# Kernel optimization log

Hardware: AMD Instinct MI355X
Metric: run time of the kernel (lower is better)

Reference implementation:

```python
"""One inference step (DEPTH layers) of a hybrid decoder with parallel head groups.

Each layer (shared residual stream, sandwich RMSNorm around every sub-layer):
  h = x + 1/2 * postnorm(SwiGLU_1(prenorm(x)))                 # macaron half-step FFN
  n = prenorm(h);  [b_a | c_a | h_a | u | v] = n @ W_in       # ONE combined input projection
    group A (short gated conv, 8 channel groups x 64):  y_a = b_a * causal_dwconv3(c_a * h_a)
    group B (chunked gMLP spatial gating, 8 heads x 64): y_b = u * (tril(W_s[h]) @ rmsnorm(v) + b_s[h])
                                                          over 128-position chunks
  h = h + postnorm(concat(rmsnorm(y_a), rmsnorm(y_b)) @ W_out)  # ONE output projection
  h = h + 1/2 * postnorm(SwiGLU_2(prenorm(h)))
  h = h + norm(sigmoid(h @ W_pg) * (p[i] @ W_pp))              # per-layer input embedding

Inputs:
  x_prompt (BATCH, SEQ, D_MODEL), x_sample (DEC_BATCH, DEC_SEQ, D_MODEL)
  p_prompt (DEPTH, BATCH, SEQ, PLE_DIM), p_sample (DEPTH, DEC_BATCH, DEC_SEQ, PLE_DIM)
  state_conv (DEPTH, DEC_BATCH, CONV_K-1, CONV_DIM): last 2 conv-input rows (c_a*h_a) of each running sequence
  weights stacked with a leading DEPTH axis.
The chunk mixer needs no state input: PAST_LEN is a multiple of CHUNK, so the sample tokens begin a new chunk.

Output tuple:
  y_prompt           (BATCH, SEQ, D_MODEL)
  y_sample           (DEC_BATCH, DEC_SEQ, D_MODEL)
  new_conv_prompt    (DEPTH, BATCH, CONV_K-1, CONV_DIM)
  new_conv_sample    (DEPTH, DEC_BATCH, CONV_K-1, CONV_DIM)
  chunk_v_prompt     (DEPTH, BATCH, n_cur(SEQ), HEADS_B, HEAD_DIM_B)        normalised v rows of the current chunk
  chunk_v_sample     (DEPTH, DEC_BATCH, n_cur(DEC_SEQ), HEADS_B, HEAD_DIM_B)
  with n_cur(L) = ((L - 1) % CHUNK) + 1.
"""
import jax, jax.numpy as jnp
from jax import lax

D_MODEL = 1024
BATCH = 8
SEQ = 2048
DEPTH = 1
DEC_BATCH = 128
DEC_SEQ = 8

MIX_WIDTH = D_MODEL
CONV_DIM = MIX_WIDTH // 2
CONV_K = 3
HEADS_B = 8
HEAD_DIM_B = (MIX_WIDTH - CONV_DIM) // HEADS_B
CHUNK_DIM = HEADS_B * HEAD_DIM_B
CHUNK = 128
D_FF = ((8 * D_MODEL // 3 + 127) // 128) * 128
PLE_DIM = 256
IN_COLS = 3 * CONV_DIM + 2 * CHUNK_DIM
EPS = 1e-6


def rmsnorm(x, g):
    xf = x.astype(jnp.float32)
    y = xf * lax.rsqrt(jnp.mean(xf * xf, axis=-1, keepdims=True) + EPS)
    return (y * g.astype(jnp.float32)).astype(x.dtype)


def swiglu(x, w_gate, w_up, w_down):
    return (jax.nn.silu(x @ w_gate) * (x @ w_up)) @ w_down


def causal_dwconv(prev, z, w):
    L = z.shape[1]
    full = jnp.concatenate([prev, z], axis=1)
    y = sum(w[k] * full[:, k:k + L] for k in range(CONV_K))
    return y, full[:, full.shape[1] - (CONV_K - 1):]


def chunk_spatial_mix(v, w_s, b_s):
    B, L, H, D = v.shape
    n_chunks = -(-L // CHUNK)
    pad = n_chunks * CHUNK - L
    vp = jnp.pad(v, ((0, 0), (0, pad), (0, 0), (0, 0))).reshape(B, n_chunks, CHUNK, H, D)
    causal = jnp.tril(jnp.ones((CHUNK, CHUNK), dtype=bool))
    wm = jnp.where(causal[None], w_s, jnp.zeros_like(w_s))
    out = jnp.einsum('hts,bcshd->bcthd', wm, vp) + b_s.T[None, None, :, :, None]
    return out.reshape(B, n_chunks * CHUNK, H, D)[:, :L]


def layer(x, p_emb, conv_prev,
          ffn1_pre_g, ffn1_post_g, ffn1_w_gate, ffn1_w_up, ffn1_w_down,
          mix_pre_g, mix_post_g, w_in, conv_w, v_norm_g, w_s, b_s, out_g_a, out_g_b, w_out,
          ffn2_pre_g, ffn2_post_g, ffn2_w_gate, ffn2_w_up, ffn2_w_down,
          ple_w_gate, ple_w_proj, ple_post_g):
    B, L, _ = x.shape
    h = x + 0.5 * rmsnorm(swiglu(rmsnorm(x, ffn1_pre_g), ffn1_w_gate, ffn1_w_up, ffn1_w_down), ffn1_post_g)
    n = rmsnorm(h, mix_pre_g)
    proj = n @ w_in
    o = 0
    b_a = proj[..., o:o + CONV_DIM]; o += CONV_DIM
    c_a = proj[..., o:o + CONV_DIM]; o += CONV_DIM
    h_a = proj[..., o:o + CONV_DIM]; o += CONV_DIM
    u = proj[..., o:o + CHUNK_DIM]; o += CHUNK_DIM
    v = proj[..., o:o + CHUNK_DIM]
    conv_out, new_conv = causal_dwconv(conv_prev, c_a * h_a, conv_w)
    y_a = b_a * conv_out
    v_n = rmsnorm(v.reshape(B, L, HEADS_B, HEAD_DIM_B), v_norm_g)
    mixed = chunk_spatial_mix(v_n, w_s, b_s)
    y_b = (u.reshape(B, L, HEADS_B, HEAD_DIM_B) * mixed).reshape(B, L, CHUNK_DIM)
    n_cur = ((L - 1) % CHUNK) + 1
    v_cur = v_n[:, L - n_cur:]
    y = jnp.concatenate([rmsnorm(y_a, out_g_a), rmsnorm(y_b, out_g_b)], axis=-1) @ w_out
    h = h + rmsnorm(y, mix_post_g)
    h = h + 0.5 * rmsnorm(swiglu(rmsnorm(h, ffn2_pre_g), ffn2_w_gate, ffn2_w_up, ffn2_w_down), ffn2_post_g)
    gate = jax.nn.sigmoid(h @ ple_w_gate)
    h = h + rmsnorm(gate * (p_emb @ ple_w_proj), ple_post_g)
    return h, new_conv, v_cur


def setup_inputs(seed: int = 0) -> dict:
    key = jax.random.key(seed)
    ks = iter(jax.random.split(key, 40))
    f32 = jnp.float32

    def nrm(shape, scale):
        return jax.random.normal(next(ks), shape, f32) * scale

    def gain(shape):
        return 1.0 + 0.05 * jax.random.normal(next(ks), shape, f32)

    d = {}
    d["x_prompt"] = nrm((BATCH, SEQ, D_MODEL), 1.0)
    d["x_sample"] = nrm((DEC_BATCH, DEC_SEQ, D_MODEL), 1.0)
    d["p_prompt"] = nrm((DEPTH, BATCH, SEQ, PLE_DIM), 1.0)
    d["p_sample"] = nrm((DEPTH, DEC_BATCH, DEC_SEQ, PLE_DIM), 1.0)
    d["state_conv"] = nrm((DEPTH, DEC_BATCH, CONV_K - 1, CONV_DIM), 1.0)
    d["ffn1_pre_g"] = gain((DEPTH, D_MODEL))
    d["ffn1_post_g"] = gain((DEPTH, D_MODEL))
    d["ffn1_w_gate"] = nrm((DEPTH, D_MODEL, D_FF), D_MODEL ** -0.5)
    d["ffn1_w_up"] = nrm((DEPTH, D_MODEL, D_FF), D_MODEL ** -0.5)
    d["ffn1_w_down"] = nrm((DEPTH, D_FF, D_MODEL), D_FF ** -0.5)
    d["mix_pre_g"] = gain((DEPTH, D_MODEL))
    d["mix_post_g"] = gain((DEPTH, D_MODEL))
    d["w_in"] = nrm((DEPTH, D_MODEL, IN_COLS), D_MODEL ** -0.5)
    d["conv_w"] = nrm((DEPTH, CONV_K, CONV_DIM), CONV_K ** -0.5)
    d["v_norm_g"] = gain((DEPTH, HEADS_B, HEAD_DIM_B))
    d["w_s"] = nrm((DEPTH, HEADS_B, CHUNK, CHUNK), CHUNK ** -0.5)
    d["b_s"] = 1.0 + nrm((DEPTH, HEADS_B, CHUNK), 0.1)
    d["out_g_a"] = gain((DEPTH, CONV_DIM))
    d["out_g_b"] = gain((DEPTH, CHUNK_DIM))
    d["w_out"] = nrm((DEPTH, MIX_WIDTH, D_MODEL), MIX_WIDTH ** -0.5)
    d["ffn2_pre_g"] = gain((DEPTH, D_MODEL))
    d["ffn2_post_g"] = gain((DEPTH, D_MODEL))
    d["ffn2_w_gate"] = nrm((DEPTH, D_MODEL, D_FF), D_MODEL ** -0.5)
    d["ffn2_w_up"] = nrm((DEPTH, D_MODEL, D_FF), D_MODEL ** -0.5)
    d["ffn2_w_down"] = nrm((DEPTH, D_FF, D_MODEL), D_FF ** -0.5)
    d["ple_w_gate"] = nrm((DEPTH, D_MODEL, D_MODEL), D_MODEL ** -0.5)
    d["ple_w_proj"] = nrm((DEPTH, PLE_DIM, D_MODEL), PLE_DIM ** -0.5)
    d["ple_post_g"] = gain((DEPTH, D_MODEL))
    return d


def reference(x_prompt, x_sample, p_prompt, p_sample, state_conv,
              ffn1_pre_g, ffn1_post_g, ffn1_w_gate, ffn1_w_up, ffn1_w_down,
              mix_pre_g, mix_post_g, w_in, conv_w, v_norm_g, w_s, b_s, out_g_a, out_g_b, w_out,
              ffn2_pre_g, ffn2_post_g, ffn2_w_gate, ffn2_w_up, ffn2_w_down,
              ple_w_gate, ple_w_proj, ple_post_g):
    hp, hs = x_prompt, x_sample
    conv_p_list, conv_s_list, vp_list, vs_list = [], [], [], []
    for i in range(DEPTH):
        w = (ffn1_pre_g[i], ffn1_post_g[i], ffn1_w_gate[i], ffn1_w_up[i], ffn1_w_down[i],
             mix_pre_g[i], mix_post_g[i], w_in[i], conv_w[i], v_norm_g[i], w_s[i], b_s[i],
             out_g_a[i], out_g_b[i], w_out[i],
             ffn2_pre_g[i], ffn2_post_g[i], ffn2_w_gate[i], ffn2_w_up[i], ffn2_w_down[i],
             ple_w_gate[i], ple_w_proj[i], ple_post_g[i])
        zeros_prev = jnp.zeros((hp.shape[0], CONV_K - 1, CONV_DIM), hp.dtype)
        hp, conv_p, v_p = layer(hp, p_prompt[i], zeros_prev, *w)
        hs, conv_s, v_s = layer(hs, p_sample[i], state_conv[i].astype(hs.dtype), *w)
        conv_p_list.append(conv_p)
        conv_s_list.append(conv_s)
        vp_list.append(v_p)
        vs_list.append(v_s)
    new_conv_prompt = jnp.stack(conv_p_list)
    new_conv_sample = jnp.stack(conv_s_list)
    chunk_v_prompt = jnp.stack(vp_list)
    chunk_v_sample = jnp.stack(vs_list)
    return (hp, hs, new_conv_prompt, new_conv_sample, chunk_v_prompt, chunk_v_sample)
```

## Files before the change

### kernel.hip

```cpp
#include <hip/hip_runtime.h>
#include <hip/hip_cooperative_groups.h>
#include <cstdio>
#include <cstdint>
namespace cg = cooperative_groups;
namespace pg8 {
#define PG8_LAS __attribute__((address_space(3)))
typedef unsigned short bf16_t;
typedef short bf16x8 __attribute__((ext_vector_type(8)));
typedef float f32x4 __attribute__((ext_vector_type(4)));
typedef unsigned u32x4 __attribute__((ext_vector_type(4)));
constexpr int BM = 256, BK = 64, HALF = 128, HTB = HALF * BK * 2  , STAGE_BYTES = 8 * HTB, NXCD = 8, WGM = 8;

__host__ __device__ __forceinline__ int lds_byte(int r, int c) { const int st = (r >> 4) * 2 + (c >> 5), rr = r & 15, cc = c & 31, ob = rr * 64 + cc * 2; return st * 1024 + (ob ^ (((ob >> 9) & 1) << 5)); }
__host__ __device__ __forceinline__ void stage_rc(int b, int& R, int& C) { const int st = b / 1024, sb = b % 1024, swz = sb ^ (((sb >> 9) & 1) << 5); R = (st >> 1) * 16 + swz / 64; C = (st & 1) * 32 + (swz % 64) / 2; }
__host__ __device__ __forceinline__ int perm32(int rho) { const int n = rho >> 4, i = rho & 15; return 8 * (i >> 2) + 4 * n + (i & 3); }

struct Unit { int pm, pn; };
struct Gemm { const bf16_t* A; const bf16_t* Bt; int M, N, K; };

struct StaticOrder {
    int nM, nN, nwg, G, c;
    __host__ __device__ void init(int M, int N, int G_, int c_) { nM = M / BM; nN = N / BM; nwg = nM * nN; G = G_; c = c_; }
    __host__ __device__ bool next(int i, Unit& u) const {
        const long L = (long)i * G + c; if (L >= nwg) return false;
        int wgid = (int)L; { const int q = nwg / NXCD, r = nwg % NXCD, xcd = wgid % NXCD, off = wgid / NXCD; wgid = (xcd < r ? xcd * (q + 1) : r * (q + 1) + (xcd - r) * q) + off; }
        const int nig = WGM * nN, gid = wgid / nig, fm = gid * WGM, gsz = (nM - fm) < WGM ? (nM - fm) : WGM;
        u.pm = fm + ((wgid % nig) % gsz); u.pn = (wgid % nig) / gsz; return true;
    }
    __device__ __forceinline__ void a_ready(const Unit&) const {}
    __device__ __forceinline__ void done(const Unit&) const {}
};
typedef unsigned u32x2 __attribute__((ext_vector_type(2)));

__device__ __forceinline__ unsigned cvt_pk_bf16(float lo, float hi) { unsigned r; asm("v_cvt_pk_bf16_f32 %0, %1, %2" : "=v"(r) : "v"(lo), "v"(hi)); return r; }
__device__ __forceinline__ float sigmoid_f(float x) { return __builtin_amdgcn_rcpf(1.0f + __builtin_amdgcn_exp2f(x * -1.44269504089f)); }

struct EpiF32 {
    static constexpr bool PERM = false, AFTER_DRAIN = false;
    float* C; int ldc;
    __device__ __forceinline__ void operator()(const f32x4 (&acc)[2][2][4][2], const Unit& u, int wr, int wc, int fr, int fq) const {
        const int row0 = u.pm * BM + wr * 64 + fr, col0 = u.pn * BM + wc * 32 + 4 * fq;
#pragma unroll
        for (int ai = 0; ai < 2; ++ai)
#pragma unroll
            for (int m = 0; m < 4; ++m) { float* rowp = C + (size_t)(row0 + ai * HALF + m * 16) * ldc + col0;
#pragma unroll
                for (int bj = 0; bj < 2; ++bj)
#pragma unroll
                    for (int n = 0; n < 2; ++n) *(f32x4*)(rowp + bj * HALF + n * 16) = acc[ai][bj][m][n]; }
    }
};
struct EpiPle {
    static constexpr bool PERM = false, AFTER_DRAIN = false;
    float* C; const float* P; int ldc;
    __device__ __forceinline__ void operator()(const f32x4 (&acc)[2][2][4][2], const Unit& u, int wr, int wc, int fr, int fq) const {
        const int row0 = u.pm * BM + wr * 64 + fr, col0 = u.pn * BM + wc * 32 + 4 * fq;
#pragma unroll
        for (int ai = 0; ai < 2; ++ai)
#pragma unroll
            for (int m = 0; m < 4; ++m) { const size_t off = (size_t)(row0 + ai * HALF + m * 16) * ldc + col0;
#pragma unroll
                for (int bj = 0; bj < 2; ++bj)
#pragma unroll
                    for (int n = 0; n < 2; ++n) { const f32x4 p = *(const f32x4*)(P + off + bj * HALF + n * 16); const f32x4 a = acc[ai][bj][m][n];
                        f32x4 o; o.x = sigmoid_f(a.x) * p.x; o.y = sigmoid_f(a.y) * p.y; o.z = sigmoid_f(a.z) * p.z; o.w = sigmoid_f(a.w) * p.w;
                        *(f32x4*)(C + off + bj * HALF + n * 16) = o; } }
    }
};
struct EpiBf16 {
    static constexpr bool PERM = true, AFTER_DRAIN = false;
    bf16_t* O; int ldc;
    __device__ __forceinline__ void operator()(const f32x4 (&acc)[2][2][4][2], const Unit& u, int wr, int wc, int fr, int fq) const {
        const int row0 = u.pm * BM + wr * 64 + fr, col0 = u.pn * BM + wc * 32 + 8 * fq;
#pragma unroll
        for (int ai = 0; ai < 2; ++ai)
#pragma unroll
            for (int m = 0; m < 4; ++m) { bf16_t* rowp = O + (size_t)(row0 + ai * HALF + m * 16) * ldc + col0;
#pragma unroll
                for (int bj = 0; bj < 2; ++bj) { const f32x4 v0 = acc[ai][bj][m][0], v1 = acc[ai][bj][m][1];
                    u32x4 w; w.x = cvt_pk_bf16(v0[0], v0[1]); w.y = cvt_pk_bf16(v0[2], v0[3]); w.z = cvt_pk_bf16(v1[0], v1[1]); w.w = cvt_pk_bf16(v1[2], v1[3]);
                    *(u32x4*)(rowp + bj * HALF) = w; } }
    }
};
struct EpiSwiglu {
    static constexpr bool PERM = true, AFTER_DRAIN = false;
    bf16_t* O; int ldc;
    __device__ __forceinline__ void operator()(const f32x4 (&acc)[2][2][4][2], const Unit& u, int wr, int wc, int fr, int fq) const {
        const int row0 = u.pm * BM + wr * 64 + fr, col0 = u.pn * HALF + wc * 32 + 8 * fq;
#pragma unroll
        for (int ai = 0; ai < 2; ++ai)
#pragma unroll
            for (int m = 0; m < 4; ++m) { bf16_t* rowp = O + (size_t)(row0 + ai * HALF + m * 16) * ldc + col0;
                const f32x4 g0 = acc[ai][0][m][0], g1 = acc[ai][0][m][1], u0 = acc[ai][1][m][0], u1 = acc[ai][1][m][1];
                f32x4 v0, v1;
#pragma unroll
                for (int j = 0; j < 4; ++j) { v0[j] = g0[j] * sigmoid_f(g0[j]) * u0[j]; v1[j] = g1[j] * sigmoid_f(g1[j]) * u1[j]; }
                u32x4 w; w.x = cvt_pk_bf16(v0[0], v0[1]); w.y = cvt_pk_bf16(v0[2], v0[3]); w.z = cvt_pk_bf16(v1[0], v1[1]); w.w = cvt_pk_bf16(v1[2], v1[3]);
                *(u32x4*)rowp = w; }
    }
};

template <class Epi, class Sched, bool ALIGN_EPI = false, bool SP2 = false>
__device__ __forceinline__ void gemm_phase(PG8_LAS unsigned char* lds, const Gemm g, const Sched& S, const Epi& E) {
    const int tid = threadIdx.x, wid = __builtin_amdgcn_readfirstlane(tid >> 6), lane = tid & 63, wr = wid >> 2, wc = wid & 3, fr = lane & 15, fq = lane >> 4;
    const int K = g.K, nt = K / BK;
    unsigned voffA[2], voffB[2];
#pragma unroll
    for (int i = 0; i < 2; ++i) { int R, C; stage_rc(tid * 16 + i * 8192, R, C); const int Rb = Epi::PERM ? ((R & ~31) + perm32(R & 31)) : R;
        voffA[i] = (unsigned)(R * K + C) * 2u; voffB[i] = (unsigned)(Rb * K + C) * 2u; }
    const size_t kstep = (size_t)(BK * 2);
    const size_t hstep = (size_t)HALF * K * 2;
    const size_t tstep = 2 * hstep;
    const unsigned ldsw = (unsigned)wid * 1024u;
    const int aoff = lds_byte(wr * 64 + fr, fq * 8), boff = lds_byte(wc * 32 + fr, fq * 8);
#define PG8_SA(b, h) (((b) * 2 + (h)) * HTB)
#define PG8_SB(b, h) ((4 + (b) * 2 + (h)) * HTB)
#define PG8_STAGE(bufoff, gbase, voff) do { _Pragma("unroll") for (int _i = 0; _i < 2; ++_i) \
        __builtin_amdgcn_global_load_lds((const unsigned*)((const char*)(gbase) + (voff)[_i]), (PG8_LAS unsigned*)(lds + (bufoff) + ldsw + _i * 8192), 16, 0, 0); } while (0)
#define PG8_LDA(dst, b, h) do { _Pragma("unroll") for (int m = 0; m < 4; ++m) _Pragma("unroll") for (int k = 0; k < 2; ++k) dst[m][k] = *(const PG8_LAS bf16x8*)(lds + PG8_SA(b, h) + aoff + m * 2048 + k * 1024); } while (0)
#define PG8_LDB(dst, b, h) do { _Pragma("unroll") for (int n = 0; n < 2; ++n) _Pragma("unroll") for (int k = 0; k < 2; ++k) dst[n][k] = *(const PG8_LAS bf16x8*)(lds + PG8_SB(b, h) + boff + n * 2048 + k * 1024); } while (0)
#define PG8_MMA(ai, bj, At, Bt) do { __builtin_amdgcn_s_setprio(1); _Pragma("unroll") for (int m = 0; m < 4; ++m) _Pragma("unroll") for (int n = 0; n < 2; ++n) _Pragma("unroll") for (int k = 0; k < 2; ++k) \
        acc[ai][bj][m][n] = __builtin_amdgcn_mfma_f32_16x16x32_bf16(Bt[n][k], At[m][k], acc[ai][bj][m][n], 0, 0, 0); __builtin_amdgcn_s_setprio(0); } while (0)
#define PG8_WAIT_V(n) asm volatile("s_waitcnt vmcnt(" #n ")" ::: "memory")
#define PG8_WAIT_L(n) asm volatile("s_waitcnt lgkmcnt(" #n ")" ::: "memory")
#define PG8_BAR __builtin_amdgcn_s_barrier()
#define PG8_SCHED __builtin_amdgcn_sched_barrier(0)
    Unit cur, nxt; int ui = 0;
    if (!S.next(0, cur)) return;
    f32x4 acc[2][2][4][2];
#pragma unroll
    for (int a = 0; a < 2; ++a)
#pragma unroll
        for (int b = 0; b < 2; ++b)
#pragma unroll
            for (int m = 0; m < 4; ++m)
#pragma unroll
                for (int n = 0; n < 2; ++n) acc[a][b][m][n] = (f32x4){0.f, 0.f, 0.f, 0.f};
    bf16x8 At[4][2], B0[2][2], B1[2][2];
    const char* cA = (const char*)g.A + (size_t)cur.pm * tstep; const char* cB = (const char*)g.Bt + (size_t)cur.pn * tstep;
    S.a_ready(cur);
    if constexpr (SP2) {
        PG8_STAGE(PG8_SB(0, 0), cB, voffB); PG8_STAGE(PG8_SB(0, 1), cB + hstep, voffB); PG8_STAGE(PG8_SA(0, 0), cA, voffA); PG8_STAGE(PG8_SA(0, 1), cA + hstep, voffA);
        if (wr == 1) PG8_BAR;
        PG8_WAIT_V(2); PG8_BAR;
        PG8_STAGE(PG8_SB(1, 0), cB + kstep, voffB); PG8_STAGE(PG8_SA(1, 0), cA + kstep, voffA); PG8_STAGE(PG8_SB(1, 1), cB + hstep + kstep, voffB);
        PG8_WAIT_V(6); PG8_BAR;
    } else {
        PG8_STAGE(PG8_SB(0, 0), cB, voffB); PG8_STAGE(PG8_SA(0, 0), cA, voffA); PG8_STAGE(PG8_SB(0, 1), cB + hstep, voffB); PG8_STAGE(PG8_SA(0, 1), cA + hstep, voffA);
        if (wr == 1) PG8_BAR;
        PG8_WAIT_V(4); PG8_BAR;
        PG8_STAGE(PG8_SB(1, 0), cB + kstep, voffB); PG8_STAGE(PG8_SA(1, 0), cA + kstep, voffA); PG8_STAGE(PG8_SB(1, 1), cB + hstep + kstep, voffB);
        PG8_WAIT_V(6); PG8_BAR;
    }
    for (;;) {
        const bool has_next = S.next(ui + 1, nxt);
        const char* nA = has_next ? (const char*)g.A + (size_t)nxt.pm * tstep : cA; const char* nB = has_next ? (const char*)g.Bt + (size_t)nxt.pn * tstep : cB;
        for (int t = 0; t < nt; t += 2) {
            const bool last = (t == nt - 2);
            const char* a1 = cA + (size_t)(t + 1) * kstep;
            const char* a2 = last ? nA : cA + (size_t)(t + 2) * kstep; const char* b2 = last ? nB : cB + (size_t)(t + 2) * kstep;
            const char* a3 = a2 + kstep; const char* b3 = b2 + kstep;
            if (last && has_next) S.a_ready(nxt);
            if constexpr (SP2) {
            PG8_LDB(B0, 0, 0); PG8_LDB(B1, 0, 1); PG8_SCHED; PG8_LDA(At, 0, 0); PG8_STAGE(PG8_SA(1, 1), a1 + hstep, voffA);
            PG8_WAIT_V(8); PG8_WAIT_L(0); PG8_BAR; PG8_MMA(0, 0, At, B0); PG8_MMA(0, 1, At, B1); PG8_BAR; PG8_SCHED;
            PG8_LDA(At, 0, 1); PG8_STAGE(PG8_SB(0, 0), b2, voffB); PG8_STAGE(PG8_SB(0, 1), b2 + hstep, voffB); PG8_STAGE(PG8_SA(0, 0), a2, voffA);
            PG8_WAIT_V(8); PG8_WAIT_L(0); PG8_BAR; PG8_MMA(1, 0, At, B0); PG8_MMA(1, 1, At, B1); PG8_BAR; PG8_SCHED;
            PG8_LDB(B0, 1, 0); PG8_LDB(B1, 1, 1); PG8_SCHED; PG8_LDA(At, 1, 0); PG8_STAGE(PG8_SA(0, 1), a2 + hstep, voffA);
            PG8_WAIT_V(8); PG8_WAIT_L(0); PG8_BAR; PG8_MMA(0, 0, At, B0); PG8_MMA(0, 1, At, B1); PG8_BAR; PG8_SCHED;
            PG8_LDA(At, 1, 1); PG8_STAGE(PG8_SB(1, 0), b3, voffB); PG8_STAGE(PG8_SB(1, 1), b3 + hstep, voffB); PG8_STAGE(PG8_SA(1, 0), a3, voffA);
            PG8_WAIT_V(8); PG8_WAIT_L(0); PG8_BAR; PG8_MMA(1, 0, At, B0); PG8_MMA(1, 1, At, B1); PG8_BAR; PG8_SCHED;
            } else {
            PG8_LDB(B0, 0, 0); PG8_SCHED; PG8_LDA(At, 0, 0); PG8_STAGE(PG8_SA(1, 1), a1 + hstep, voffA);
            PG8_WAIT_L(8); PG8_BAR; PG8_WAIT_L(0); PG8_MMA(0, 0, At, B0); PG8_BAR; PG8_SCHED;
            PG8_LDB(B1, 0, 1); PG8_STAGE(PG8_SB(0, 0), b2, voffB);
            PG8_BAR; PG8_WAIT_L(0); PG8_MMA(0, 1, At, B1); PG8_BAR;
            PG8_LDA(At, 0, 1); PG8_STAGE(PG8_SA(0, 0), a2, voffA);
            PG8_BAR; PG8_WAIT_L(0); PG8_MMA(1, 0, At, B0); PG8_BAR; PG8_SCHED;
            PG8_STAGE(PG8_SB(0, 1), b2 + hstep, voffB);
            PG8_WAIT_V(6); PG8_BAR; PG8_MMA(1, 1, At, B1); PG8_BAR;
            PG8_LDB(B0, 1, 0); PG8_SCHED; PG8_LDA(At, 1, 0); PG8_STAGE(PG8_SA(0, 1), a2 + hstep, voffA);
            PG8_WAIT_L(8); PG8_BAR; PG8_WAIT_L(0); PG8_MMA(0, 0, At, B0); PG8_BAR; PG8_SCHED;
            PG8_LDB(B1, 1, 1); PG8_STAGE(PG8_SB(1, 0), b3, voffB);
            PG8_BAR; PG8_WAIT_L(0); PG8_MMA(0, 1, At, B1); PG8_BAR;
            PG8_LDA(At, 1, 1); PG8_STAGE(PG8_SA(1, 0), a3, voffA);
            PG8_BAR; PG8_WAIT_L(0); PG8_MMA(1, 0, At, B0); PG8_BAR; PG8_SCHED;
            PG8_STAGE(PG8_SB(1, 1), b3 + hstep, voffB);
            PG8_WAIT_V(6); PG8_BAR; PG8_MMA(1, 1, At, B1); PG8_BAR;
            }
        }
        if constexpr (ALIGN_EPI) { if (wr == 0) PG8_BAR; }
        if constexpr (!Epi::AFTER_DRAIN) { E(acc, cur, wr, wc, fr, fq); S.done(cur); }
        if (!has_next) break;
#pragma unroll
        for (int a = 0; a < 2; ++a)
#pragma unroll
            for (int b = 0; b < 2; ++b)
#pragma unroll
                for (int m = 0; m < 4; ++m)
#pragma unroll
                    for (int n = 0; n < 2; ++n) acc[a][b][m][n] = (f32x4){0.f, 0.f, 0.f, 0.f};
        cur = nxt; cA = nA; cB = nB; ++ui;
        if constexpr (ALIGN_EPI) { if (wr == 1) PG8_BAR; }
    }
    PG8_WAIT_V(0);
    if constexpr (!ALIGN_EPI) { if (wr == 0) PG8_BAR; }
    PG8_BAR;
    if constexpr (Epi::AFTER_DRAIN) { E.fused(acc, cur, wr, wc, fr, fq, lds, wid, lane); S.done(cur); }
#undef PG8_SA
#undef PG8_SB
#undef PG8_STAGE
#undef PG8_LDA
#undef PG8_LDB
#undef PG8_MMA
#undef PG8_WAIT_V
#undef PG8_WAIT_L
#undef PG8_BAR
#undef PG8_SCHED
}
}

using pg8::bf16_t; using pg8::bf16x8; using pg8::f32x4; using pg8::u32x4; using pg8::u32x2; using pg8::cvt_pk_bf16;
#define LAS __attribute__((address_space(3)))
#define XB_TMO      128
#define XB_XCNT(j)  (256  + 64 * (j))
#define XB_XSUB(j)  (1280 + 64 * (j))
#define XB_XGEN(j)  (2304 + 64 * (j))
#define XB_TOP      3328
#define XB_TOPGEN   3392
#define XCD_BAR_WORDS 3456
#define XB_SPIN_CAP (1u << 18)

__device__ __forceinline__ unsigned xb_ld(unsigned* p)              { return __hip_atomic_load(p, __ATOMIC_RELAXED, __HIP_MEMORY_SCOPE_AGENT); }
__device__ __forceinline__ unsigned xb_add(unsigned* p, unsigned v) { return __hip_atomic_fetch_add(p, v, __ATOMIC_RELAXED, __HIP_MEMORY_SCOPE_AGENT); }
__device__ __forceinline__ unsigned xb_xcc_id() { return (unsigned)__builtin_amdgcn_s_getreg((3 << 11) | 20) & 0xFu; }
#define XB_SPIN(cond, bar) do { unsigned _sp = 0; while (cond) { __builtin_amdgcn_s_sleep(1); \
    if ((++_sp & 255u) == 0u) { if (xb_ld(&(bar)[XB_TMO])) break; if (_sp > XB_SPIN_CAP) { atomicAdd(&(bar)[XB_TMO], 1u); break; } } } } while (0)

struct XcdBarrier {
    unsigned* bar; unsigned x;
    volatile LAS unsigned* st;
};

__device__ __forceinline__ XcdBarrier xcd_barrier_post(unsigned* bar, volatile LAS unsigned* st) {
    XcdBarrier b; b.bar = bar; b.x = xb_xcc_id(); b.st = st;
    if (threadIdx.x == 0) (void)xb_add(&bar[XB_XCNT(b.x)], 1u);
    return b;
}
__device__ __forceinline__ void xcd_barrier_complete(unsigned* bar, unsigned x, unsigned& nloc, unsigned& nx) {
    const unsigned G = gridDim.x * gridDim.y * gridDim.z;
    unsigned sum, cnt, mine, sp = 0u;
    for (;;) {
        sum = 0u; cnt = 0u; mine = 0u;
#pragma unroll
        for (unsigned j = 0; j < 16; ++j) { const unsigned c = xb_ld(&bar[XB_XCNT(j)]); sum += c; cnt += (c > 0u) ? 1u : 0u; mine = (j == x) ? c : mine; }
        if (sum == G) break;
        __builtin_amdgcn_s_sleep(1);
        if ((++sp & 255u) == 0u) { if (xb_ld(&bar[XB_TMO])) break; if (sp > XB_SPIN_CAP) { atomicAdd(&bar[XB_TMO], 1u); break; } }
    }
    nloc = mine > 0u ? mine : 1u; nx = cnt > 0u ? cnt : 1u;
}

__device__ __forceinline__ void xcd_barrier(const XcdBarrier& b) {
    asm volatile("s_waitcnt vmcnt(0)" ::: "memory");
    __syncthreads();
    if (threadIdx.x == 0) {
        unsigned* bar = b.bar;
        __builtin_amdgcn_s_waitcnt(0);
        unsigned nloc = b.st[0], nx = b.st[1];
        if (nloc == 0u) { xcd_barrier_complete(bar, b.x, nloc, nx); b.st[0] = nloc; b.st[1] = nx; }
        const unsigned old = xb_add(&bar[XB_XSUB(b.x)], 1u);
        const unsigned gen = old / nloc;
        if (old + 1u == (gen + 1u) * nloc) {
            __builtin_amdgcn_fence(__ATOMIC_RELEASE, "agent");
            asm volatile("s_waitcnt vmcnt(0)" ::: "memory");
            const unsigned og = xb_add(&bar[XB_TOP], 1u);
            const unsigned tg = og / nx;
            if (og + 1u == (tg + 1u) * nx) xb_add(&bar[XB_TOPGEN], 1u);
            else XB_SPIN(xb_ld(&bar[XB_TOPGEN]) == tg, bar);
            __builtin_amdgcn_fence(__ATOMIC_ACQUIRE, "agent");
            xb_add(&bar[XB_XGEN(b.x)], 1u);
            asm volatile("s_waitcnt vmcnt(0)" ::: "memory");
        } else {
            XB_SPIN(xb_ld(&bar[XB_XGEN(b.x)]) == gen, bar);
            __builtin_amdgcn_fence(__ATOMIC_ACQUIRE, "agent");
            asm volatile("s_waitcnt vmcnt(0)" ::: "memory");
        }
    }
    __syncthreads();
}


#ifndef MK_COOP
#define MK_COOP 1
#endif
constexpr int M_ = 17408, MP_ = 16384, DM = 1024, FF = 2816, NGU = 5632, NIN = 2560, PLE = 256;
constexpr float EPS_ = 1e-6f;
constexpr int LDS_BYTES = 147456;
constexpr int NPHASE = 14;
constexpr size_t WS_WGU1 = 0;
constexpr size_t WS_WD1 = WS_WGU1 + (size_t)NGU * DM * 2;
constexpr size_t WS_WIN = WS_WD1 + (size_t)DM * FF * 2;
constexpr size_t WS_WOUT = WS_WIN + (size_t)NIN * DM * 2;
constexpr size_t WS_WGU2 = WS_WOUT + (size_t)DM * DM * 2;
constexpr size_t WS_WD2 = WS_WGU2 + (size_t)NGU * DM * 2;
constexpr size_t WS_WPG = WS_WD2 + (size_t)DM * FF * 2;
constexpr size_t WS_WPP = WS_WPG + (size_t)DM * DM * 2;
constexpr size_t WS_XN = WS_WPP + (size_t)DM * PLE * 2;
constexpr size_t WS_ACT = WS_XN + (size_t)M_ * DM * 2;
constexpr size_t WS_D = WS_ACT + (size_t)M_ * FF * 2;
constexpr size_t WS_END = WS_D + (size_t)M_ * DM * 4;
constexpr size_t WS_BAR = WS_END;
constexpr size_t WS_TOTAL = WS_BAR + (size_t)XCD_BAR_WORDS * 4;
constexpr size_t WS_PROJ = WS_ACT;
constexpr size_t WS_PP = WS_ACT;
constexpr size_t WS_PB = WS_ACT + (size_t)M_ * DM * 4;
static_assert(WS_PB + (size_t)M_ * PLE * 2 <= WS_D, "aliases fit");
constexpr size_t OUT_NCP = 17825792, OUT_NCS = 17833984, OUT_CVP = 17965056, OUT_CVS = 18489344;

struct Args { const float* in[28]; float* out; unsigned char* ws; int ph_lo, ph_hi; };

__device__ __forceinline__ float wave_sum(float v) {
#pragma unroll
    for (int o = 1; o < 64; o <<= 1) v += __shfl_xor(v, o);
    return v;
}
__device__ __forceinline__ float bf_lo(unsigned w) { return __uint_as_float(w << 16); }
__device__ __forceinline__ float bf_hi(unsigned w) { return __uint_as_float(w & 0xffff0000u); }
__device__ __forceinline__ float dot4(f32x4 a) { return (a.x * a.x + a.y * a.y) + (a.z * a.z + a.w * a.w); }
#define LDS_WAIT() asm volatile("s_waitcnt lgkmcnt(0)" ::: "memory")

__device__ __forceinline__ void transpose_item(const float* __restrict__ W, int K, int N, bf16_t* __restrict__ WT, int k0, int n0, int drow0, LAS float* scr, int lane) {
#pragma unroll 8
    for (int i = 0; i < 32; ++i) { const int kk = 2 * i + (lane >> 5); scr[kk * 33 + (lane & 31)] = W[(size_t)(k0 + kk) * N + n0 + (lane & 31)]; }
    LDS_WAIT();
    const int c = lane & 7;
#pragma unroll
    for (int j = 0; j < 4; ++j) { const int n = (lane >> 3) + 8 * j; const LAS float* s = scr + (8 * c) * 33 + n;
        u32x4 o; o.x = cvt_pk_bf16(s[0 * 33], s[1 * 33]); o.y = cvt_pk_bf16(s[2 * 33], s[3 * 33]); o.z = cvt_pk_bf16(s[4 * 33], s[5 * 33]); o.w = cvt_pk_bf16(s[6 * 33], s[7 * 33]);
        *(u32x4*)(WT + (size_t)(drow0 + n) * K + k0 + 8 * c) = o; }
    LDS_WAIT();
}

template <int MODE>
__device__ __forceinline__ void rowpass(const float* __restrict__ dbuf, const float* resP, const float* resS, float* hout, bf16_t* __restrict__ xn,
                                        const float* __restrict__ gpost, float sc, const float* __restrict__ gnext, int gw, int NGW, int lane) {
    f32x4 gp[4], gn[4];
#pragma unroll
    for (int j = 0; j < 4; ++j) { gp[j] = (MODE & 1) ? ((const f32x4*)gpost)[lane + 64 * j] : (f32x4){0.f, 0.f, 0.f, 0.f}; gn[j] = (MODE & 4) ? ((const f32x4*)gnext)[lane + 64 * j] : (f32x4){0.f, 0.f, 0.f, 0.f}; }
    for (int m = gw; m < M_; m += NGW) {
        const float* rrow = (m < MP_) ? resP + (size_t)m * DM : resS + (size_t)(m - MP_) * DM;
        f32x4 h[4];
#pragma unroll
        for (int j = 0; j < 4; ++j) h[j] = ((const f32x4*)rrow)[lane + 64 * j];
        if (MODE & 1) {
            const f32x4* dr = (const f32x4*)(dbuf + (size_t)m * DM) + lane;
            f32x4 d[4]; float ss = 0.f;
#pragma unroll
            for (int j = 0; j < 4; ++j) { d[j] = dr[64 * j]; ss += dot4(d[j]); }
            const float rs = sc * rsqrtf(wave_sum(ss) * (1.0f / DM) + EPS_);
#pragma unroll
            for (int j = 0; j < 4; ++j) h[j] += d[j] * rs * gp[j];
        }
        if (MODE & 2) { f32x4* ho = (f32x4*)(hout + (size_t)m * DM) + lane;
#pragma unroll
            for (int j = 0; j < 4; ++j) ho[64 * j] = h[j]; }
        if (MODE & 4) {
            float s2 = 0.f;
#pragma unroll
            for (int j = 0; j < 4; ++j) s2 += dot4(h[j]);
            const float rs2 = rsqrtf(wave_sum(s2) * (1.0f / DM) + EPS_);
            u32x2* o = (u32x2*)(xn + (size_t)m * DM) + lane;
#pragma unroll
            for (int j = 0; j < 4; ++j) { const f32x4 v = h[j] * rs2 * gn[j]; u32x2 w; w.x = cvt_pk_bf16(v.x, v.y); w.y = cvt_pk_bf16(v.z, v.w); o[64 * j] = w; }
        } else if (MODE & 8) {
            u32x2* o = (u32x2*)(xn + (size_t)m * DM) + lane;
#pragma unroll
            for (int j = 0; j < 4; ++j) { const f32x4 v = h[j]; u32x2 w; w.x = cvt_pk_bf16(v.x, v.y); w.y = cvt_pk_bf16(v.z, v.w); o[64 * j] = w; }
        }
    }
}

__device__ __forceinline__ f32x4 bf4(unsigned a, unsigned b) { return (f32x4){bf_lo(a), bf_hi(a), bf_lo(b), bf_hi(b)}; }

__device__ __forceinline__ void mixer_phase(const Args& a, LAS unsigned char* lds, const bf16_t* __restrict__ PROJ, bf16_t* __restrict__ YC, int wave, int lane) {
    constexpr int VP = 272;
    LAS float* part = (LAS float*)(lds + 512 * VP);
    const int fr = lane & 15, fq = lane >> 4;
    const float* __restrict__ wsm = a.in[15]; const float* __restrict__ bsm = a.in[16];
    float* out = a.out;
    for (int u = blockIdx.x; u < 272; u += gridDim.x) {
        const bool samp = (u >= 256);
        const int R0 = u * 64;
        int s0 = 0, t0 = 0;
        if (!samp) { s0 = (u & 31) * 64; t0 = s0 & 127; }
        const int CB = R0 - t0, kext = t0 + 64;
        {
            const f32x4 vg0 = *(const f32x4*)(a.in[14] + lane * 8), vg1 = *(const f32x4*)(a.in[14] + lane * 8 + 4);
            for (int s = wave; s < kext; s += 8) {
                const int row = CB + s;
                const u32x4 raw = *(const u32x4*)(PROJ + (size_t)row * NIN + 2048 + lane * 8);
                f32x4 v0 = bf4(raw.x, raw.y), v1 = bf4(raw.z, raw.w);
                float ss = dot4(v0) + dot4(v1);
                ss += __shfl_xor(ss, 1); ss += __shfl_xor(ss, 2); ss += __shfl_xor(ss, 4);
                const float rs = rsqrtf(ss * (1.0f / 64.0f) + EPS_);
                v0 = v0 * rs * vg0; v1 = v1 * rs * vg1;
                LAS bf16_t* dst = (LAS bf16_t*)(lds + (lane * 8) * VP + s * 2);
                const unsigned p0 = cvt_pk_bf16(v0.x, v0.y), p1 = cvt_pk_bf16(v0.z, v0.w), p2 = cvt_pk_bf16(v1.x, v1.y), p3 = cvt_pk_bf16(v1.z, v1.w);
                dst[0 * (VP / 2)] = (bf16_t)(p0 & 0xffffu); dst[1 * (VP / 2)] = (bf16_t)(p0 >> 16);
                dst[2 * (VP / 2)] = (bf16_t)(p1 & 0xffffu); dst[3 * (VP / 2)] = (bf16_t)(p1 >> 16);
                dst[4 * (VP / 2)] = (bf16_t)(p2 & 0xffffu); dst[5 * (VP / 2)] = (bf16_t)(p2 >> 16);
                dst[6 * (VP / 2)] = (bf16_t)(p3 & 0xffffu); dst[7 * (VP / 2)] = (bf16_t)(p3 >> 16);
                if (s >= t0) {
                    if (samp) { float* o = out + OUT_CVS + (size_t)(row - MP_) * 512 + lane * 8; *(f32x4*)o = v0; *(f32x4*)(o + 4) = v1; }
                    else if (s0 - t0 == 1920) { float* o = out + OUT_CVP + (size_t)((u >> 5) * 128 + s) * 512 + lane * 8; *(f32x4*)o = v0; *(f32x4*)(o + 4) = v1; }
                }
            }
        }
        __syncthreads();
        const int h = wave;
        f32x4 acc[4][4];
#pragma unroll
        for (int i = 0; i < 4; ++i)
#pragma unroll
            for (int j = 0; j < 4; ++j) acc[i][j] = (f32x4){0.f, 0.f, 0.f, 0.f};
        const int nkb = kext >> 5;
        for (int kb = 0; kb < nkb; ++kb) {
            bf16x8 af[4];
#pragma unroll
            for (int tb = 0; tb < 4; ++tb) {
                f32x4 w0, w1; int lim;
                if (!samp) { const int tt = t0 + tb * 16 + fr, sb = kb * 32 + fq * 8; const float* wp = wsm + (size_t)(h * 128 + tt) * 128 + sb;
                    w0 = *(const f32x4*)wp; w1 = *(const f32x4*)(wp + 4); lim = tt - sb; }
                else { const int tt = fr & 7; const float* wp = wsm + (size_t)(h * 128 + tt) * 128;
                    w0 = *(const f32x4*)wp; w1 = *(const f32x4*)(wp + 4); lim = ((kb * 4 + fq) == (tb * 2 + (fr >> 3))) ? tt : -1; }
                w0.x = (0 <= lim) ? w0.x : 0.f; w0.y = (1 <= lim) ? w0.y : 0.f; w0.z = (2 <= lim) ? w0.z : 0.f; w0.w = (3 <= lim) ? w0.w : 0.f;
                w1.x = (4 <= lim) ? w1.x : 0.f; w1.y = (5 <= lim) ? w1.y : 0.f; w1.z = (6 <= lim) ? w1.z : 0.f; w1.w = (7 <= lim) ? w1.w : 0.f;
                u32x4 pk; pk.x = cvt_pk_bf16(w0.x, w0.y); pk.y = cvt_pk_bf16(w0.z, w0.w); pk.z = cvt_pk_bf16(w1.x, w1.y); pk.w = cvt_pk_bf16(w1.z, w1.w);
                af[tb] = __builtin_bit_cast(bf16x8, pk);
            }
#pragma unroll
            for (int db = 0; db < 4; ++db) {
                const bf16x8 bfv = *(const LAS bf16x8*)(lds + (h * 64 + db * 16 + fr) * VP + (kb * 32 + fq * 8) * 2);
#pragma unroll
                for (int tb = 0; tb < 4; ++tb) acc[tb][db] = __builtin_amdgcn_mfma_f32_16x16x32_bf16(bfv, af[tb], acc[tb][db], 0, 0, 0);
            }
        }
#pragma unroll
        for (int tb = 0; tb < 4; ++tb) {
            const int t = tb * 16 + fr; const int tt = samp ? (fr & 7) : (t0 + t); const float bias = bsm[h * 128 + tt];
            const bf16_t* up = PROJ + (size_t)(R0 + t) * NIN + 1536 + h * 64 + fq * 4;
            float s = 0.f;
#pragma unroll
            for (int db = 0; db < 4; ++db) { const u32x2 ur = *(const u32x2*)(up + db * 16); const f32x4 uu = bf4(ur.x, ur.y);
                const f32x4 y = uu * (acc[tb][db] + bias); acc[tb][db] = y; s += dot4(y); }
            s += __shfl_xor(s, 16); s += __shfl_xor(s, 32);
            if (fq == 0) part[h * 64 + t] = s;
        }
        __syncthreads();
#pragma unroll
        for (int tb = 0; tb < 4; ++tb) {
            const int t = tb * 16 + fr; float tot = 0.f;
#pragma unroll
            for (int hh = 0; hh < 8; ++hh) tot += part[hh * 64 + t];
            const float rs = rsqrtf(tot * (1.0f / 512.0f) + EPS_);
            bf16_t* yp = YC + (size_t)(R0 + t) * DM + 512 + h * 64 + fq * 4;
#pragma unroll
            for (int db = 0; db < 4; ++db) { const f32x4 gb = *(const f32x4*)(a.in[18] + h * 64 + db * 16 + fq * 4); const f32x4 y = acc[tb][db] * rs * gb;
                u32x2 w; w.x = cvt_pk_bf16(y.x, y.y); w.y = cvt_pk_bf16(y.z, y.w); *(u32x2*)(yp + db * 16) = w; }
        }
        {
            const int c0 = lane * 8; const float* cw = a.in[13];
            const f32x4 w0a = *(const f32x4*)(cw + c0), w0b = *(const f32x4*)(cw + c0 + 4), w1a = *(const f32x4*)(cw + 512 + c0), w1b = *(const f32x4*)(cw + 512 + c0 + 4),
                        w2a = *(const f32x4*)(cw + 1024 + c0), w2b = *(const f32x4*)(cw + 1024 + c0 + 4);
            const f32x4 gaa = *(const f32x4*)(a.in[17] + c0), gab = *(const f32x4*)(a.in[17] + c0 + 4);
            f32x4 zp2a = {0.f, 0.f, 0.f, 0.f}, zp2b = zp2a, zp1a = zp2a, zp1b = zp2a;
            const int rb = R0 + wave * 8; const int sb_ = (u - 256) * 8 + wave;
            if (samp) { const float* st = a.in[4] + (size_t)sb_ * 1024 + c0; zp2a = *(const f32x4*)st; zp2b = *(const f32x4*)(st + 4); zp1a = *(const f32x4*)(st + 512); zp1b = *(const f32x4*)(st + 516); }
            else if (s0 + wave * 8 > 0) {
                const bf16_t* p2 = PROJ + (size_t)(rb - 2) * NIN + c0; const bf16_t* p1 = p2 + NIN;
                const u32x4 c2 = *(const u32x4*)(p2 + 512), h2 = *(const u32x4*)(p2 + 1024), c1 = *(const u32x4*)(p1 + 512), h1 = *(const u32x4*)(p1 + 1024);
                zp2a = bf4(c2.x, c2.y) * bf4(h2.x, h2.y); zp2b = bf4(c2.z, c2.w) * bf4(h2.z, h2.w); zp1a = bf4(c1.x, c1.y) * bf4(h1.x, h1.y); zp1b = bf4(c1.z, c1.w) * bf4(h1.z, h1.w);
            }
            f32x4 ya[8], yb[8]; float ss[8];
#pragma unroll
            for (int i = 0; i < 8; ++i) {
                const bf16_t* pr = PROJ + (size_t)(rb + i) * NIN + c0;
                const u32x4 braw = *(const u32x4*)pr, craw = *(const u32x4*)(pr + 512), hraw = *(const u32x4*)(pr + 1024);
                const f32x4 za = bf4(craw.x, craw.y) * bf4(hraw.x, hraw.y), zb = bf4(craw.z, craw.w) * bf4(hraw.z, hraw.w);
                const f32x4 ca = w0a * zp2a + w1a * zp1a + w2a * za, cb = w0b * zp2b + w1b * zp1b + w2b * zb;
                ya[i] = bf4(braw.x, braw.y) * ca; yb[i] = bf4(braw.z, braw.w) * cb;
                ss[i] = wave_sum(dot4(ya[i]) + dot4(yb[i]));
                if (i >= 6) {
                    if (samp) { float* o = out + OUT_NCS + ((size_t)sb_ * 2 + (i - 6)) * 512 + c0; *(f32x4*)o = za; *(f32x4*)(o + 4) = zb; }
                    else if ((u & 31) == 31 && wave == 7) { float* o = out + OUT_NCP + ((size_t)(u >> 5) * 2 + (i - 6)) * 512 + c0; *(f32x4*)o = za; *(f32x4*)(o + 4) = zb; }
                }
                zp2a = zp1a; zp2b = zp1b; zp1a = za; zp1b = zb;
            }
#pragma unroll
            for (int i = 0; i < 8; ++i) {
                const float rs = rsqrtf(ss[i] * (1.0f / 512.0f) + EPS_);
                const f32x4 y0 = ya[i] * rs * gaa, y1 = yb[i] * rs * gab;
                u32x4 w; w.x = cvt_pk_bf16(y0.x, y0.y); w.y = cvt_pk_bf16(y0.z, y0.w); w.z = cvt_pk_bf16(y1.x, y1.y); w.w = cvt_pk_bf16(y1.z, y1.w);
                *(u32x4*)(YC + (size_t)(rb + i) * DM + c0) = w;
            }
        }
        __syncthreads();
    }
}

template <bool COOP>
__global__ void __launch_bounds__(512, 2) fwd_kernel(Args a) {
    extern __shared__ __attribute__((aligned(16))) unsigned char lds_raw[];
    LAS unsigned char* lds = (LAS unsigned char*)lds_raw;
    const int tid = threadIdx.x, lane = tid & 63, wave = __builtin_amdgcn_readfirstlane(tid >> 6);
    const int G = gridDim.x, gw = blockIdx.x * 8 + wave, NGW = G * 8;
    unsigned char* ws = a.ws;
    bf16_t* WGU1 = (bf16_t*)(ws + WS_WGU1); bf16_t* WD1 = (bf16_t*)(ws + WS_WD1); bf16_t* WIN = (bf16_t*)(ws + WS_WIN); bf16_t* WOUT = (bf16_t*)(ws + WS_WOUT);
    bf16_t* WGU2 = (bf16_t*)(ws + WS_WGU2); bf16_t* WD2 = (bf16_t*)(ws + WS_WD2); bf16_t* WPG = (bf16_t*)(ws + WS_WPG); bf16_t* WPP = (bf16_t*)(ws + WS_WPP);
    bf16_t* XN = (bf16_t*)(ws + WS_XN); bf16_t* ACT = (bf16_t*)(ws + WS_ACT); bf16_t* PROJ = (bf16_t*)(ws + WS_PROJ); bf16_t* PB = (bf16_t*)(ws + WS_PB);
    float* DB = (float*)(ws + WS_D); float* PP = (float*)(ws + WS_PP);
    float* H = a.out;
#define IN(k) (a.ph_lo <= (k) && (k) < a.ph_hi)
    XcdBarrier bar; bar.bar = (unsigned*)(ws + WS_BAR); bar.x = 0; bar.st = nullptr;
    if (COOP) {
        volatile LAS unsigned* st = (volatile LAS unsigned*)(lds + LDS_BYTES - 16);
        if (tid < 4) st[tid] = 0u;
        __syncthreads();
        bar = xcd_barrier_post((unsigned*)(ws + WS_BAR), st);
        if (a.ph_lo < 0) cg::this_grid().sync();
    }
#define SEAM(k) do { if (COOP && IN(k) && IN((k) + 1)) xcd_barrier(bar); } while (0)

    if (IN(0)) {
        LAS float* scr = (LAS float*)(lds + wave * 8448);
        constexpr int I_G = (DM / 64) * (FF / 32), I_D = (FF / 64) * (DM / 32), I_IN = (DM / 64) * (NIN / 32), I_O = (DM / 64) * (DM / 32), I_PP = (PLE / 64) * (DM / 32);
        constexpr int NITEMS = 4 * I_G + 2 * I_D + I_IN + 2 * I_O + I_PP;
        for (int it = gw; it < NITEMS; it += NGW) {
            int r = it; const float* W; int K, N; bf16_t* WT; int mode = 0;
            if (r < I_G) { W = a.in[7]; K = DM; N = FF; WT = WGU1; mode = 1; }
            else if ((r -= I_G) < I_G) { W = a.in[8]; K = DM; N = FF; WT = WGU1; mode = 2; }
            else if ((r -= I_G) < I_G) { W = a.in[22]; K = DM; N = FF; WT = WGU2; mode = 1; }
            else if ((r -= I_G) < I_G) { W = a.in[23]; K = DM; N = FF; WT = WGU2; mode = 2; }
            else if ((r -= I_G) < I_D) { W = a.in[9]; K = FF; N = DM; WT = WD1; }
            else if ((r -= I_D) < I_D) { W = a.in[24]; K = FF; N = DM; WT = WD2; }
            else if ((r -= I_D) < I_IN) { W = a.in[12]; K = DM; N = NIN; WT = WIN; }
            else if ((r -= I_IN) < I_O) { W = a.in[19]; K = DM; N = DM; WT = WOUT; }
            else if ((r -= I_O) < I_O) { W = a.in[25]; K = DM; N = DM; WT = WPG; }
            else { r -= I_O; W = a.in[26]; K = PLE; N = DM; WT = WPP; }
            const int nblk = N / 32, kb = r / nblk, nb = r % nblk, k0 = 64 * kb, n0 = 32 * nb;
            int drow0 = n0; if (mode) drow0 = (n0 >> 7) * 256 + (n0 & 127) + (mode == 2 ? 128 : 0);
            transpose_item(W, K, N, WT, k0, n0, drow0, scr, lane);
        }
        rowpass<4>(nullptr, a.in[0], a.in[1], nullptr, XN, nullptr, 0.f, a.in[5], gw, NGW, lane);
    }
    SEAM(0);
    if (IN(1)) { pg8::Gemm g{XN, WGU1, M_, NGU, DM}; pg8::StaticOrder S; S.init(M_, NGU, G, (int)blockIdx.x); pg8::EpiSwiglu E{ACT, FF};
        pg8::gemm_phase<pg8::EpiSwiglu, pg8::StaticOrder, true, true>(lds, g, S, E); }
    SEAM(1);
    if (IN(2)) { pg8::Gemm g{ACT, WD1, M_, DM, FF}; pg8::StaticOrder S; S.init(M_, DM, G, (int)blockIdx.x); pg8::EpiF32 E{DB, DM};
        pg8::gemm_phase<pg8::EpiF32, pg8::StaticOrder, true, true>(lds, g, S, E); }
    SEAM(2);
    if (IN(3)) rowpass<1 | 2 | 4>(DB, a.in[0], a.in[1], H, XN, a.in[6], 0.5f, a.in[10], gw, NGW, lane);
    SEAM(3);
    if (IN(4)) { pg8::Gemm g{XN, WIN, M_, NIN, DM}; pg8::StaticOrder S; S.init(M_, NIN, G, (int)blockIdx.x); pg8::EpiBf16 E{PROJ, NIN};
        pg8::gemm_phase<pg8::EpiBf16, pg8::StaticOrder, true, true>(lds, g, S, E); }
    SEAM(4);
    if (IN(5)) mixer_phase(a, lds, PROJ, XN, wave, lane);
    SEAM(5);
    if (IN(6)) { pg8::Gemm g{XN, WOUT, M_, DM, DM}; pg8::StaticOrder S; S.init(M_, DM, G, (int)blockIdx.x); pg8::EpiF32 E{DB, DM};
        pg8::gemm_phase<pg8::EpiF32, pg8::StaticOrder, true, true>(lds, g, S, E); }
    SEAM(6);
    if (IN(7)) rowpass<1 | 2 | 4>(DB, H, H + (size_t)MP_ * DM, H, XN, a.in[11], 1.0f, a.in[20], gw, NGW, lane);
    SEAM(7);
    if (IN(8)) { pg8::Gemm g{XN, WGU2, M_, NGU, DM}; pg8::StaticOrder S; S.init(M_, NGU, G, (int)blockIdx.x); pg8::EpiSwiglu E{ACT, FF};
        pg8::gemm_phase<pg8::EpiSwiglu, pg8::StaticOrder, true, true>(lds, g, S, E); }
    SEAM(8);
    if (IN(9)) { pg8::Gemm g{ACT, WD2, M_, DM, FF}; pg8::StaticOrder S; S.init(M_, DM, G, (int)blockIdx.x); pg8::EpiF32 E{DB, DM};
        pg8::gemm_phase<pg8::EpiF32, pg8::StaticOrder, true, true>(lds, g, S, E); }
    SEAM(9);
    if (IN(10)) {
        rowpass<1 | 2 | 8>(DB, H, H + (size_t)MP_ * DM, H, XN, a.in[21], 0.5f, nullptr, gw, NGW, lane);
        for (int m = gw; m < M_; m += NGW) { const float* pr = (m < MP_) ? a.in[2] + (size_t)m * PLE : a.in[3] + (size_t)(m - MP_) * PLE;
            const f32x4 v = ((const f32x4*)pr)[lane]; u32x2 w; w.x = cvt_pk_bf16(v.x, v.y); w.y = cvt_pk_bf16(v.z, v.w); ((u32x2*)(PB + (size_t)m * PLE))[lane] = w; }
    }
    SEAM(10);
    if (IN(11)) { pg8::Gemm g{PB, WPP, M_, DM, PLE}; pg8::StaticOrder S; S.init(M_, DM, G, (int)blockIdx.x); pg8::EpiF32 E{PP, DM};
        pg8::gemm_phase<pg8::EpiF32, pg8::StaticOrder, true, true>(lds, g, S, E); }
    if (IN(12)) { pg8::Gemm g{XN, WPG, M_, DM, DM}; pg8::StaticOrder S; S.init(M_, DM, G, (int)blockIdx.x); pg8::EpiPle E{DB, PP, DM};
        pg8::gemm_phase<pg8::EpiPle, pg8::StaticOrder, true, true>(lds, g, S, E); }
    SEAM(12);
    if (IN(13)) rowpass<1 | 2>(DB, H, H + (size_t)MP_ * DM, H, nullptr, a.in[27], 1.0f, nullptr, gw, NGW, lane);
#undef IN
#undef SEAM
}

extern "C" void kernel_launch(void* const* d_in, const int* in_sizes, int n_in, void* d_out, int out_size, void* d_ws, size_t ws_size, hipStream_t stream) {
    static int grid = 0;
    if (grid == 0) {
        if (n_in != 28 || out_size != 19013632 || ws_size < WS_TOTAL) { fprintf(stderr, "kernel_launch: unexpected shapes: n_in %d out %d ws %zu (need %zu)\n", n_in, out_size, ws_size, (size_t)WS_TOTAL); grid = -1; return; }
        int dev = 0, cus = 0, per_cu = 0;
        if (hipGetDevice(&dev) != hipSuccess || hipDeviceGetAttribute(&cus, hipDeviceAttributeMultiprocessorCount, dev) != hipSuccess) { fprintf(stderr, "kernel_launch: device query failed\n"); grid = -1; return; }
        if (hipFuncSetAttribute((const void*)fwd_kernel<true>, hipFuncAttributeMaxDynamicSharedMemorySize, LDS_BYTES) != hipSuccess ||
            hipFuncSetAttribute((const void*)fwd_kernel<false>, hipFuncAttributeMaxDynamicSharedMemorySize, LDS_BYTES) != hipSuccess) { fprintf(stderr, "kernel_launch: hipFuncSetAttribute failed\n"); grid = -1; return; }
        if (hipOccupancyMaxActiveBlocksPerMultiprocessor(&per_cu, (const void*)fwd_kernel<true>, 512, LDS_BYTES) != hipSuccess || per_cu < 1) { fprintf(stderr, "kernel_launch: occupancy query says %d blocks per CU\n", per_cu); per_cu = 1; }
        (void)hipGetLastError();
        grid = cus * per_cu;
        fprintf(stderr, "kernel_launch: grid %d (cus %d x %d)\n", grid, cus, per_cu);
    }
    if (grid < 0) return;
    Args a{};
    for (int i = 0; i < 28; ++i) a.in[i] = (const float*)d_in[i];
    a.out = (float*)d_out; a.ws = (unsigned char*)d_ws;
#if MK_COOP
    if (hipMemsetAsync((char*)d_ws + WS_BAR, 0, (size_t)XCD_BAR_WORDS * 4, stream) != hipSuccess) { fprintf(stderr, "kernel_launch: memset of the barrier words failed\n"); return; }
    a.ph_lo = 0; a.ph_hi = NPHASE;
    void* args[] = {&a};
    const hipError_t e = hipLaunchCooperativeKernel((const void*)fwd_kernel<true>, dim3(grid), dim3(512), args, LDS_BYTES, stream);
    if (e != hipSuccess) fprintf(stderr, "kernel_launch: cooperative launch failed: %s (grid %d)\n", hipGetErrorString(e), grid);
#else
    for (int p = 0; p < NPHASE; ++p) { a.ph_lo = p; a.ph_hi = p + 1; hipLaunchKernelGGL(fwd_kernel<false>, dim3(grid), dim3(512), LDS_BYTES, stream, a); }
#endif
}
```

Before: 1.145 ms.

## Split-K the decode-row GEMMs into fp32 slabs and store prompt deltas as bf16

The N=1024 output GEMMs (FFN down, W_out, PLE gate) now handle the prompt rows as full tiles and the 1024 sample rows as split-K slices written to separate fp32 slabs. The following rowpass sums those slabs, and for the PLE step applies the sigmoid gating there. Prompt-row deltas are stored in bf16 instead of fp32 to halve that traffic. The aim is more parallel work units on the tail M-tiles and less memory written. The cost is extra slab workspace, an extra reduction pass, and bf16 rounding on the residual deltas. A debug REP duplication macro is also added, off by default.

```diff
diff --git a/kernel.hip b/kernel.hip
--- a/kernel.hip
+++ b/kernel.hip
@@ -3,6 +3,7 @@
 #include <cstdio>
 #include <cstdint>
 namespace cg = cooperative_groups;
+#define MK_DUP 0u
 namespace pg8 {
 #define PG8_LAS __attribute__((address_space(3)))
 typedef unsigned short bf16_t;
@@ -15,8 +16,8 @@
 __host__ __device__ __forceinline__ void stage_rc(int b, int& R, int& C) { const int st = b / 1024, sb = b % 1024, swz = sb ^ (((sb >> 9) & 1) << 5); R = (st >> 1) * 16 + swz / 64; C = (st & 1) * 32 + (swz % 64) / 2; }
 __host__ __device__ __forceinline__ int perm32(int rho) { const int n = rho >> 4, i = rho & 15; return 8 * (i >> 2) + 4 * n + (i & 3); }
 
-struct Unit { int pm, pn; };
-struct Gemm { const bf16_t* A; const bf16_t* Bt; int M, N, K; };
+struct Unit { int pm, pn, ks; };
+struct Gemm { const bf16_t* A; const bf16_t* Bt; int ld, K; };
 
 struct StaticOrder {
     int nM, nN, nwg, G, c;
@@ -25,7 +26,16 @@
         const long L = (long)i * G + c; if (L >= nwg) return false;
         int wgid = (int)L; { const int q = nwg / NXCD, r = nwg % NXCD, xcd = wgid % NXCD, off = wgid / NXCD; wgid = (xcd < r ? xcd * (q + 1) : r * (q + 1) + (xcd - r) * q) + off; }
         const int nig = WGM * nN, gid = wgid / nig, fm = gid * WGM, gsz = (nM - fm) < WGM ? (nM - fm) : WGM;
-        u.pm = fm + ((wgid % nig) % gsz); u.pn = (wgid % nig) / gsz; return true;
+        u.pm = fm + ((wgid % nig) % gsz); u.pn = (wgid % nig) / gsz; u.ks = 0; return true;
+    }
+    __device__ __forceinline__ void a_ready(const Unit&) const {}
+    __device__ __forceinline__ void done(const Unit&) const {}
+};
+struct SubOrder {
+    int pm0, npm, nN, nsl, G, c;
+    __host__ __device__ bool next(int i, Unit& u) const {
+        const int L = i * G + c; if (c < 0 || L >= npm * nN * nsl) return false;
+        const int t = L / nsl; u.ks = L - t * nsl; u.pn = t % nN; u.pm = pm0 + t / nN; return true;
     }
     __device__ __forceinline__ void a_ready(const Unit&) const {}
     __device__ __forceinline__ void done(const Unit&) const {}
@@ -52,7 +62,7 @@
 };
 struct EpiPle {
     static constexpr bool PERM = false, AFTER_DRAIN = false;
-    float* C; const float* P; int ldc;
+    bf16_t* T; const float* P; int ldc;
     __device__ __forceinline__ void operator()(const f32x4 (&acc)[2][2][4][2], const Unit& u, int wr, int wc, int fr, int fq) const {
         const int row0 = u.pm * BM + wr * 64 + fr, col0 = u.pn * BM + wc * 32 + 4 * fq;
 #pragma unroll
@@ -63,8 +73,24 @@
                 for (int bj = 0; bj < 2; ++bj)
 #pragma unroll
                     for (int n = 0; n < 2; ++n) { const f32x4 p = *(const f32x4*)(P + off + bj * HALF + n * 16); const f32x4 a = acc[ai][bj][m][n];
-                        f32x4 o; o.x = sigmoid_f(a.x) * p.x; o.y = sigmoid_f(a.y) * p.y; o.z = sigmoid_f(a.z) * p.z; o.w = sigmoid_f(a.w) * p.w;
-                        *(f32x4*)(C + off + bj * HALF + n * 16) = o; } }
+                        u32x2 w; w.x = cvt_pk_bf16(sigmoid_f(a.x) * p.x, sigmoid_f(a.y) * p.y); w.y = cvt_pk_bf16(sigmoid_f(a.z) * p.z, sigmoid_f(a.w) * p.w);
+                        *(u32x2*)(T + off + bj * HALF + n * 16) = w; } }
+    }
+};
+struct EpiF32Slab {
+    static constexpr bool PERM = false, AFTER_DRAIN = false;
+    float* base; int pm0;
+    __device__ __forceinline__ void operator()(const f32x4 (&acc)[2][2][4][2], const Unit& u, int wr, int wc, int fr, int fq) const {
+        const int row0 = (u.pm - pm0) * BM + wr * 64 + fr, col0 = u.pn * BM + wc * 32 + 4 * fq;
+        float* C = base + ((size_t)u.ks << 20);
+#pragma unroll
+        for (int ai = 0; ai < 2; ++ai)
+#pragma unroll
+            for (int m = 0; m < 4; ++m) { float* rowp = C + (size_t)(row0 + ai * HALF + m * 16) * 1024 + col0;
+#pragma unroll
+                for (int bj = 0; bj < 2; ++bj)
+#pragma unroll
+                    for (int n = 0; n < 2; ++n) *(f32x4*)(rowp + bj * HALF + n * 16) = acc[ai][bj][m][n]; }
     }
 };
 struct EpiBf16 {
@@ -107,10 +133,10 @@
     unsigned voffA[2], voffB[2];
 #pragma unroll
     for (int i = 0; i < 2; ++i) { int R, C; stage_rc(tid * 16 + i * 8192, R, C); const int Rb = Epi::PERM ? ((R & ~31) + perm32(R & 31)) : R;
-        voffA[i] = (unsigned)(R * K + C) * 2u; voffB[i] = (unsigned)(Rb * K + C) * 2u; }
+        voffA[i] = (unsigned)(R * g.ld + C) * 2u; voffB[i] = (unsigned)(Rb * g.ld + C) * 2u; }
     const size_t kstep = (size_t)(BK * 2);
-    const size_t hstep = (size_t)HALF * K * 2;
-    const size_t tstep = 2 * hstep;
+    const size_t hstepA = (size_t)HALF * g.ld * 2, hstepB = hstepA;
+    const size_t kslice = (size_t)K * 2;
     const unsigned ldsw = (unsigned)wid * 1024u;
     const int aoff = lds_byte(wr * 64 + fr, fq * 8), boff = lds_byte(wc * 32 + fr, fq * 8);
 #define PG8_SA(b, h) (((b) * 2 + (h)) * HTB)
@@ -137,24 +163,24 @@
 #pragma unroll
                 for (int n = 0; n < 2; ++n) acc[a][b][m][n] = (f32x4){0.f, 0.f, 0.f, 0.f};
     bf16x8 At[4][2], B0[2][2], B1[2][2];
-    const char* cA = (const char*)g.A + (size_t)cur.pm * tstep; const char* cB = (const char*)g.Bt + (size_t)cur.pn * tstep;
+    const char* cA = (const char*)g.A + (size_t)cur.pm * 2 * hstepA + (size_t)cur.ks * kslice; const char* cB = (const char*)g.Bt + (size_t)cur.pn * 2 * hstepB + (size_t)cur.ks * kslice;
     S.a_ready(cur);
     if constexpr (SP2) {
-        PG8_STAGE(PG8_SB(0, 0), cB, voffB); PG8_STAGE(PG8_SB(0, 1), cB + hstep, voffB); PG8_STAGE(PG8_SA(0, 0), cA, voffA); PG8_STAGE(PG8_SA(0, 1), cA + hstep, voffA);
+        PG8_STAGE(PG8_SB(0, 0), cB, voffB); PG8_STAGE(PG8_SB(0, 1), cB + hstepB, voffB); PG8_STAGE(PG8_SA(0, 0), cA, voffA); PG8_STAGE(PG8_SA(0, 1), cA + hstepA, voffA);
         if (wr == 1) PG8_BAR;
         PG8_WAIT_V(2); PG8_BAR;
-        PG8_STAGE(PG8_SB(1, 0), cB + kstep, voffB); PG8_STAGE(PG8_SA(1, 0), cA + kstep, voffA); PG8_STAGE(PG8_SB(1, 1), cB + hstep + kstep, voffB);
+        PG8_STAGE(PG8_SB(1, 0), cB + kstep, voffB); PG8_STAGE(PG8_SA(1, 0), cA + kstep, voffA); PG8_STAGE(PG8_SB(1, 1), cB + hstepB + kstep, voffB);
         PG8_WAIT_V(6); PG8_BAR;
     } else {
-        PG8_STAGE(PG8_SB(0, 0), cB, voffB); PG8_STAGE(PG8_SA(0, 0), cA, voffA); PG8_STAGE(PG8_SB(0, 1), cB + hstep, voffB); PG8_STAGE(PG8_SA(0, 1), cA + hstep, voffA);
+        PG8_STAGE(PG8_SB(0, 0), cB, voffB); PG8_STAGE(PG8_SA(0, 0), cA, voffA); PG8_STAGE(PG8_SB(0, 1), cB + hstepB, voffB); PG8_STAGE(PG8_SA(0, 1), cA + hstepA, voffA);
         if (wr == 1) PG8_BAR;
         PG8_WAIT_V(4); PG8_BAR;
-        PG8_STAGE(PG8_SB(1, 0), cB + kstep, voffB); PG8_STAGE(PG8_SA(1, 0), cA + kstep, voffA); PG8_STAGE(PG8_SB(1, 1), cB + hstep + kstep, voffB);
+        PG8_STAGE(PG8_SB(1, 0), cB + kstep, voffB); PG8_STAGE(PG8_SA(1, 0), cA + kstep, voffA); PG8_STAGE(PG8_SB(1, 1), cB + hstepB + kstep, voffB);
         PG8_WAIT_V(6); PG8_BAR;
     }
     for (;;) {
         const bool has_next = S.next(ui + 1, nxt);
-        const char* nA = has_next ? (const char*)g.A + (size_t)nxt.pm * tstep : cA; const char* nB = has_next ? (const char*)g.Bt + (size_t)nxt.pn * tstep : cB;
+        const char* nA = has_next ? (const char*)g.A + (size_t)nxt.pm * 2 * hstepA + (size_t)nxt.ks * kslice : cA; const char* nB = has_next ? (const char*)g.Bt + (size_t)nxt.pn * 2 * hstepB + (size_t)nxt.ks * kslice : cB;
         for (int t = 0; t < nt; t += 2) {
             const bool last = (t == nt - 2);
             const char* a1 = cA + (size_t)(t + 1) * kstep;
@@ -162,30 +188,30 @@
             const char* a3 = a2 + kstep; const char* b3 = b2 + kstep;
             if (last && has_next) S.a_ready(nxt);
             if constexpr (SP2) {
-            PG8_LDB(B0, 0, 0); PG8_LDB(B1, 0, 1); PG8_SCHED; PG8_LDA(At, 0, 0); PG8_STAGE(PG8_SA(1, 1), a1 + hstep, voffA);
+            PG8_LDB(B0, 0, 0); PG8_LDB(B1, 0, 1); PG8_SCHED; PG8_LDA(At, 0, 0); PG8_STAGE(PG8_SA(1, 1), a1 + hstepA, voffA);
             PG8_WAIT_V(8); PG8_WAIT_L(0); PG8_BAR; PG8_MMA(0, 0, At, B0); PG8_MMA(0, 1, At, B1); PG8_BAR; PG8_SCHED;
-            PG8_LDA(At, 0, 1); PG8_STAGE(PG8_SB(0, 0), b2, voffB); PG8_STAGE(PG8_SB(0, 1), b2 + hstep, voffB); PG8_STAGE(PG8_SA(0, 0), a2, voffA);
+            PG8_LDA(At, 0, 1); PG8_STAGE(PG8_SB(0, 0), b2, voffB); PG8_STAGE(PG8_SB(0, 1), b2 + hstepB, voffB); PG8_STAGE(PG8_SA(0, 0), a2, voffA);
             PG8_WAIT_V(8); PG8_WAIT_L(0); PG8_BAR; PG8_MMA(1, 0, At, B0); PG8_MMA(1, 1, At, B1); PG8_BAR; PG8_SCHED;
-            PG8_LDB(B0, 1, 0); PG8_LDB(B1, 1, 1); PG8_SCHED; PG8_LDA(At, 1, 0); PG8_STAGE(PG8_SA(0, 1), a2 + hstep, voffA);
+            PG8_LDB(B0, 1, 0); PG8_LDB(B1, 1, 1); PG8_SCHED; PG8_LDA(At, 1, 0); PG8_STAGE(PG8_SA(0, 1), a2 + hstepA, voffA);
             PG8_WAIT_V(8); PG8_WAIT_L(0); PG8_BAR; PG8_MMA(0, 0, At, B0); PG8_MMA(0, 1, At, B1); PG8_BAR; PG8_SCHED;
-            PG8_LDA(At, 1, 1); PG8_STAGE(PG8_SB(1, 0), b3, voffB); PG8_STAGE(PG8_SB(1, 1), b3 + hstep, voffB); PG8_STAGE(PG8_SA(1, 0), a3, voffA);
+            PG8_LDA(At, 1, 1); PG8_STAGE(PG8_SB(1, 0), b3, voffB); PG8_STAGE(PG8_SB(1, 1), b3 + hstepB, voffB); PG8_STAGE(PG8_SA(1, 0), a3, voffA);
             PG8_WAIT_V(8); PG8_WAIT_L(0); PG8_BAR; PG8_MMA(1, 0, At, B0); PG8_MMA(1, 1, At, B1); PG8_BAR; PG8_SCHED;
             } else {
-            PG8_LDB(B0, 0, 0); PG8_SCHED; PG8_LDA(At, 0, 0); PG8_STAGE(PG8_SA(1, 1), a1 + hstep, voffA);
+            PG8_LDB(B0, 0, 0); PG8_SCHED; PG8_LDA(At, 0, 0); PG8_STAGE(PG8_SA(1, 1), a1 + hstepA, voffA);
             PG8_WAIT_L(8); PG8_BAR; PG8_WAIT_L(0); PG8_MMA(0, 0, At, B0); PG8_BAR; PG8_SCHED;
             PG8_LDB(B1, 0, 1); PG8_STAGE(PG8_SB(0, 0), b2, voffB);
             PG8_BAR; PG8_WAIT_L(0); PG8_MMA(0, 1, At, B1); PG8_BAR;
             PG8_LDA(At, 0, 1); PG8_STAGE(PG8_SA(0, 0), a2, voffA);
             PG8_BAR; PG8_WAIT_L(0); PG8_MMA(1, 0, At, B0); PG8_BAR; PG8_SCHED;
-            PG8_STAGE(PG8_SB(0, 1), b2 + hstep, voffB);
+            PG8_STAGE(PG8_SB(0, 1), b2 + hstepB, voffB);
             PG8_WAIT_V(6); PG8_BAR; PG8_MMA(1, 1, At, B1); PG8_BAR;
-            PG8_LDB(B0, 1, 0); PG8_SCHED; PG8_LDA(At, 1, 0); PG8_STAGE(PG8_SA(0, 1), a2 + hstep, voffA);
+            PG8_LDB(B0, 1, 0); PG8_SCHED; PG8_LDA(At, 1, 0); PG8_STAGE(PG8_SA(0, 1), a2 + hstepA, voffA);
             PG8_WAIT_L(8); PG8_BAR; PG8_WAIT_L(0); PG8_MMA(0, 0, At, B0); PG8_BAR; PG8_SCHED;
             PG8_LDB(B1, 1, 1); PG8_STAGE(PG8_SB(1, 0), b3, voffB);
             PG8_BAR; PG8_WAIT_L(0); PG8_MMA(0, 1, At, B1); PG8_BAR;
             PG8_LDA(At, 1, 1); PG8_STAGE(PG8_SA(1, 0), a3, voffA);
             PG8_BAR; PG8_WAIT_L(0); PG8_MMA(1, 0, At, B0); PG8_BAR; PG8_SCHED;
-            PG8_STAGE(PG8_SB(1, 1), b3 + hstep, voffB);
+            PG8_STAGE(PG8_SB(1, 1), b3 + hstepB, voffB);
             PG8_WAIT_V(6); PG8_BAR; PG8_MMA(1, 1, At, B1); PG8_BAR;
             }
         }
@@ -291,6 +317,9 @@
 }
 
 
+#ifndef MK_DUP
+#define MK_DUP 0u
+#endif
 #ifndef MK_COOP
 #define MK_COOP 1
 #endif
@@ -309,7 +338,8 @@
 constexpr size_t WS_XN = WS_WPP + (size_t)DM * PLE * 2;
 constexpr size_t WS_ACT = WS_XN + (size_t)M_ * DM * 2;
 constexpr size_t WS_D = WS_ACT + (size_t)M_ * FF * 2;
-constexpr size_t WS_END = WS_D + (size_t)M_ * DM * 4;
+constexpr size_t WS_SLAB = WS_D + (size_t)M_ * DM * 2;
+constexpr size_t WS_END = WS_SLAB + (size_t)11 * 1024 * 1024 * 4;
 constexpr size_t WS_BAR = WS_END;
 constexpr size_t WS_TOTAL = WS_BAR + (size_t)XCD_BAR_WORDS * 4;
 constexpr size_t WS_PROJ = WS_ACT;
@@ -342,8 +372,9 @@
     LDS_WAIT();
 }
 
+__device__ __forceinline__ f32x4 bf4(unsigned a, unsigned b) { return (f32x4){bf_lo(a), bf_hi(a), bf_lo(b), bf_hi(b)}; }
 template <int MODE>
-__device__ __forceinline__ void rowpass(const float* __restrict__ dbuf, const float* resP, const float* resS, float* hout, bf16_t* __restrict__ xn,
+__device__ __forceinline__ void rowpass(const bf16_t* __restrict__ dbuf, const float* __restrict__ slab, int nsl, const float* __restrict__ pp, const float* resP, const float* resS, float* hout, bf16_t* __restrict__ xn,
                                         const float* __restrict__ gpost, float sc, const float* __restrict__ gnext, int gw, int NGW, int lane) {
     f32x4 gp[4], gn[4];
 #pragma unroll
@@ -354,10 +385,21 @@
 #pragma unroll
         for (int j = 0; j < 4; ++j) h[j] = ((const f32x4*)rrow)[lane + 64 * j];
         if (MODE & 1) {
-            const f32x4* dr = (const f32x4*)(dbuf + (size_t)m * DM) + lane;
             f32x4 d[4]; float ss = 0.f;
-#pragma unroll
-            for (int j = 0; j < 4; ++j) { d[j] = dr[64 * j]; ss += dot4(d[j]); }
+            if (m < MP_) { const u32x2* dr = (const u32x2*)(dbuf + (size_t)m * DM) + lane;
+#pragma unroll
+                for (int j = 0; j < 4; ++j) { const u32x2 w = dr[64 * j]; d[j] = bf4(w.x, w.y); } }
+            else { const f32x4* sr = (const f32x4*)(slab + (size_t)(m - MP_) * DM) + lane;
+#pragma unroll
+                for (int j = 0; j < 4; ++j) d[j] = sr[64 * j];
+                for (int s = 1; s < nsl; ++s) { sr += (1 << 18);
+#pragma unroll
+                    for (int j = 0; j < 4; ++j) d[j] += sr[64 * j]; }
+                if (MODE & 16) { const f32x4* pr = (const f32x4*)(pp + (size_t)m * DM) + lane;
+#pragma unroll
+                    for (int j = 0; j < 4; ++j) { const f32x4 p = pr[64 * j]; d[j].x = pg8::sigmoid_f(d[j].x) * p.x; d[j].y = pg8::sigmoid_f(d[j].y) * p.y; d[j].z = pg8::sigmoid_f(d[j].z) * p.z; d[j].w = pg8::sigmoid_f(d[j].w) * p.w; } } }
+#pragma unroll
+            for (int j = 0; j < 4; ++j) ss += dot4(d[j]);
             const float rs = sc * rsqrtf(wave_sum(ss) * (1.0f / DM) + EPS_);
 #pragma unroll
             for (int j = 0; j < 4; ++j) h[j] += d[j] * rs * gp[j];
@@ -380,8 +422,6 @@
         }
     }
 }
-
-__device__ __forceinline__ f32x4 bf4(unsigned a, unsigned b) { return (f32x4){bf_lo(a), bf_hi(a), bf_lo(b), bf_hi(b)}; }
 
 __device__ __forceinline__ void mixer_phase(const Args& a, LAS unsigned char* lds, const bf16_t* __restrict__ PROJ, bf16_t* __restrict__ YC, int wave, int lane) {
     constexpr int VP = 272;
@@ -509,19 +549,24 @@
     }
 }
 
+__device__ __forceinline__ int fresh_tid() { int t = threadIdx.x; asm volatile("" : "+v"(t)); return t; }
 template <bool COOP>
 __global__ void __launch_bounds__(512, 2) fwd_kernel(Args a) {
     extern __shared__ __attribute__((aligned(16))) unsigned char lds_raw[];
     LAS unsigned char* lds = (LAS unsigned char*)lds_raw;
-    const int tid = threadIdx.x, lane = tid & 63, wave = __builtin_amdgcn_readfirstlane(tid >> 6);
-    const int G = gridDim.x, gw = blockIdx.x * 8 + wave, NGW = G * 8;
+    const int tid = threadIdx.x;
+    const int G = gridDim.x, NGW = G * 8;
+#define LANE_ (fresh_tid() & 63)
+#define WAVE_ (__builtin_amdgcn_readfirstlane(fresh_tid() >> 6))
+#define GW_ ((int)blockIdx.x * 8 + WAVE_)
     unsigned char* ws = a.ws;
     bf16_t* WGU1 = (bf16_t*)(ws + WS_WGU1); bf16_t* WD1 = (bf16_t*)(ws + WS_WD1); bf16_t* WIN = (bf16_t*)(ws + WS_WIN); bf16_t* WOUT = (bf16_t*)(ws + WS_WOUT);
     bf16_t* WGU2 = (bf16_t*)(ws + WS_WGU2); bf16_t* WD2 = (bf16_t*)(ws + WS_WD2); bf16_t* WPG = (bf16_t*)(ws + WS_WPG); bf16_t* WPP = (bf16_t*)(ws + WS_WPP);
     bf16_t* XN = (bf16_t*)(ws + WS_XN); bf16_t* ACT = (bf16_t*)(ws + WS_ACT); bf16_t* PROJ = (bf16_t*)(ws + WS_PROJ); bf16_t* PB = (bf16_t*)(ws + WS_PB);
-    float* DB = (float*)(ws + WS_D); float* PP = (float*)(ws + WS_PP);
+    bf16_t* DB = (bf16_t*)(ws + WS_D); float* SLAB = (float*)(ws + WS_SLAB); float* PP = (float*)(ws + WS_PP);
     float* H = a.out;
 #define IN(k) (a.ph_lo <= (k) && (k) < a.ph_hi)
+#define REP(k) for (int rep_ = 0; rep_ < (((MK_DUP >> (k)) & 1u) ? 2 : 1); ++rep_)
     XcdBarrier bar; bar.bar = (unsigned*)(ws + WS_BAR); bar.x = 0; bar.st = nullptr;
     if (COOP) {
         volatile LAS unsigned* st = (volatile LAS unsigned*)(lds + LDS_BYTES - 16);
@@ -532,8 +577,8 @@
     }
 #define SEAM(k) do { if (COOP && IN(k) && IN((k) + 1)) xcd_barrier(bar); } while (0)
 
-    if (IN(0)) {
-        LAS float* scr = (LAS float*)(lds + wave * 8448);
+    if (IN(0)) REP(0) {
+        const int lane = LANE_, wave = WAVE_, gw = GW_; LAS float* scr = (LAS float*)(lds + wave * 8448);
         constexpr int I_G = (DM / 64) * (FF / 32), I_D = (FF / 64) * (DM / 32), I_IN = (DM / 64) * (NIN / 32), I_O = (DM / 64) * (DM / 32), I_PP = (PLE / 64) * (DM / 32);
         constexpr int NITEMS = 4 * I_G + 2 * I_D + I_IN + 2 * I_O + I_PP;
         for (int it = gw; it < NITEMS; it += NGW) {
@@ -552,45 +597,45 @@
             int drow0 = n0; if (mode) drow0 = (n0 >> 7) * 256 + (n0 & 127) + (mode == 2 ? 128 : 0);
             transpose_item(W, K, N, WT, k0, n0, drow0, scr, lane);
         }
-        rowpass<4>(nullptr, a.in[0], a.in[1], nullptr, XN, nullptr, 0.f, a.in[5], gw, NGW, lane);
+        rowpass<4>(nullptr, nullptr, 0, nullptr, a.in[0], a.in[1], nullptr, XN, nullptr, 0.f, a.in[5], gw, NGW, lane);
     }
     SEAM(0);
-    if (IN(1)) { pg8::Gemm g{XN, WGU1, M_, NGU, DM}; pg8::StaticOrder S; S.init(M_, NGU, G, (int)blockIdx.x); pg8::EpiSwiglu E{ACT, FF};
-        pg8::gemm_phase<pg8::EpiSwiglu, pg8::StaticOrder, true, true>(lds, g, S, E); }
+    const int bid = (int)blockIdx.x;
+#define GEMM_FULL(EPI, Aop, Bop, KK, MM, NN, ...) do { pg8::Gemm g_{Aop, Bop, KK, KK}; pg8::StaticOrder S_; S_.init(MM, NN, G, bid); pg8::EPI E_{__VA_ARGS__}; \
+        pg8::gemm_phase<pg8::EPI, pg8::StaticOrder, true, true>(lds, g_, S_, E_); } while (0)
+#define GEMM_SPLIT(Aop, Bop, KK, NSL, ROT) do { pg8::Gemm g_{Aop, Bop, KK, 256}; pg8::SubOrder S_{64, 4, 4, NSL, G, (bid + (ROT)) % G}; pg8::EpiF32Slab E_{SLAB, 64}; \
+        pg8::gemm_phase<pg8::EpiF32Slab, pg8::SubOrder, true, true>(lds, g_, S_, E_); } while (0)
+    if (IN(1)) REP(1) GEMM_FULL(EpiSwiglu, XN, WGU1, DM, M_, NGU, ACT, FF);
     SEAM(1);
-    if (IN(2)) { pg8::Gemm g{ACT, WD1, M_, DM, FF}; pg8::StaticOrder S; S.init(M_, DM, G, (int)blockIdx.x); pg8::EpiF32 E{DB, DM};
-        pg8::gemm_phase<pg8::EpiF32, pg8::StaticOrder, true, true>(lds, g, S, E); }
+    if (IN(2)) REP(2) { GEMM_FULL(EpiBf16, ACT, WD1, FF, MP_, DM, DB, DM); GEMM_SPLIT(ACT, WD1, FF, 11, 0); }
     SEAM(2);
-    if (IN(3)) rowpass<1 | 2 | 4>(DB, a.in[0], a.in[1], H, XN, a.in[6], 0.5f, a.in[10], gw, NGW, lane);
+    if (IN(3)) REP(3) rowpass<1 | 2 | 4>(DB, SLAB, 11, nullptr, a.in[0], a.in[1], H, XN, a.in[6], 0.5f, a.in[10], GW_, NGW, LANE_);
     SEAM(3);
-    if (IN(4)) { pg8::Gemm g{XN, WIN, M_, NIN, DM}; pg8::StaticOrder S; S.init(M_, NIN, G, (int)blockIdx.x); pg8::EpiBf16 E{PROJ, NIN};
-        pg8::gemm_phase<pg8::EpiBf16, pg8::StaticOrder, true, true>(lds, g, S, E); }
+    if (IN(4)) REP(4) GEMM_FULL(EpiBf16, XN, WIN, DM, M_, NIN, PROJ, NIN);
     SEAM(4);
-    if (IN(5)) mixer_phase(a, lds, PROJ, XN, wave, lane);
+    if (IN(5)) REP(5) mixer_phase(a, lds, PROJ, XN, WAVE_, LANE_);
     SEAM(5);
-    if (IN(6)) { pg8::Gemm g{XN, WOUT, M_, DM, DM}; pg8::StaticOrder S; S.init(M_, DM, G, (int)blockIdx.x); pg8::EpiF32 E{DB, DM};
-        pg8::gemm_phase<pg8::EpiF32, pg8::StaticOrder, true, true>(lds, g, S, E); }
+    if (IN(6)) REP(6) { GEMM_FULL(EpiBf16, XN, WOUT, DM, MP_, DM, DB, DM); GEMM_SPLIT(XN, WOUT, DM, 4, 0); }
     SEAM(6);
-    if (IN(7)) rowpass<1 | 2 | 4>(DB, H, H + (size_t)MP_ * DM, H, XN, a.in[11], 1.0f, a.in[20], gw, NGW, lane);
+    if (IN(7)) rowpass<1 | 2 | 4>(DB, SLAB, 4, nullptr, H, H + (size_t)MP_ * DM, H, XN, a.in[11], 1.0f, a.in[20], GW_, NGW, LANE_);
     SEAM(7);
-    if (IN(8)) { pg8::Gemm g{XN, WGU2, M_, NGU, DM}; pg8::StaticOrder S; S.init(M_, NGU, G, (int)blockIdx.x); pg8::EpiSwiglu E{ACT, FF};
-        pg8::gemm_phase<pg8::EpiSwiglu, pg8::StaticOrder, true, true>(lds, g, S, E); }
+    if (IN(8)) REP(8) GEMM_FULL(EpiSwiglu, XN, WGU2, DM, M_, NGU, ACT, FF);
     SEAM(8);
-    if (IN(9)) { pg8::Gemm g{ACT, WD2, M_, DM, FF}; pg8::StaticOrder S; S.init(M_, DM, G, (int)blockIdx.x); pg8::EpiF32 E{DB, DM};
-        pg8::gemm_phase<pg8::EpiF32, pg8::StaticOrder, true, true>(lds, g, S, E); }
+    if (IN(9)) REP(9) { GEMM_FULL(EpiBf16, ACT, WD2, FF, MP_, DM, DB, DM); GEMM_SPLIT(ACT, WD2, FF, 11, 0); }
     SEAM(9);
     if (IN(10)) {
-        rowpass<1 | 2 | 8>(DB, H, H + (size_t)MP_ * DM, H, XN, a.in[21], 0.5f, nullptr, gw, NGW, lane);
+        rowpass<1 | 2 | 8>(DB, SLAB, 11, nullptr, H, H + (size_t)MP_ * DM, H, XN, a.in[21], 0.5f, nullptr, GW_, NGW, LANE_);
+        const int lane = LANE_, gw = GW_;
         for (int m = gw; m < M_; m += NGW) { const float* pr = (m < MP_) ? a.in[2] + (size_t)m * PLE : a.in[3] + (size_t)(m - MP_) * PLE;
             const f32x4 v = ((const f32x4*)pr)[lane]; u32x2 w; w.x = cvt_pk_bf16(v.x, v.y); w.y = cvt_pk_bf16(v.z, v.w); ((u32x2*)(PB + (size_t)m * PLE))[lane] = w; }
     }
     SEAM(10);
-    if (IN(11)) { pg8::Gemm g{PB, WPP, M_, DM, PLE}; pg8::StaticOrder S; S.init(M_, DM, G, (int)blockIdx.x); pg8::EpiF32 E{PP, DM};
-        pg8::gemm_phase<pg8::EpiF32, pg8::StaticOrder, true, true>(lds, g, S, E); }
-    if (IN(12)) { pg8::Gemm g{XN, WPG, M_, DM, DM}; pg8::StaticOrder S; S.init(M_, DM, G, (int)blockIdx.x); pg8::EpiPle E{DB, PP, DM};
-        pg8::gemm_phase<pg8::EpiPle, pg8::StaticOrder, true, true>(lds, g, S, E); }
+    if (IN(11)) REP(11) { GEMM_FULL(EpiF32, PB, WPP, PLE, MP_, DM, PP, DM);
+        { pg8::Gemm g_{PB, WPP, PLE, PLE}; pg8::SubOrder S_{64, 4, 4, 1, G, (bid >= 64 && bid < 80) ? bid - 64 : -1}; pg8::EpiF32 E_{PP, DM};
+          pg8::gemm_phase<pg8::EpiF32, pg8::SubOrder, true, true>(lds, g_, S_, E_); } }
+    if (IN(12)) REP(12) { GEMM_FULL(EpiPle, XN, WPG, DM, MP_, DM, DB, PP, DM); GEMM_SPLIT(XN, WPG, DM, 4, 0); }
     SEAM(12);
-    if (IN(13)) rowpass<1 | 2>(DB, H, H + (size_t)MP_ * DM, H, nullptr, a.in[27], 1.0f, nullptr, gw, NGW, lane);
+    if (IN(13)) rowpass<1 | 2 | 16>(DB, SLAB, 4, PP, H, H + (size_t)MP_ * DM, H, nullptr, a.in[27], 1.0f, nullptr, GW_, NGW, LANE_);
 #undef IN
 #undef SEAM
 }
```

Result: faster. 1.060 ms (-7.4%).
